# Kernel tuning notes

Measured on AMD Instinct MI355X. Metric: run time of the kernel, lower is better.

## Reference

```python
"""One inference step of a Hymba-style hybrid streaming encoder (DEPTH layers).

Each layer has one pre-RMSNorm mixer sub-layer. A single combined input projection
produces, from the normalised residual, columns partitioned between two parallel
head groups:
  group A (8 heads x 64): chunked attention over the own chunk + previous 8 chunks
           (CHUNK=64, 576-key band) with a learned per-head bias indexed by clipped
           relative distance (streaming Conformer / U2 style);
  group B (8 heads x 64): forgetting attention (FoX): softmax logits plus
           sum_{s<j<=t} log sigmoid(w_f.x_j + b_f), per-frame causal, no other
           positional encoding, swept in 128-query blocks.
Each group also gets a SiLU gate path of its own width (Mamba-style widening) that
multiplies the group output; both gated outputs are concatenated and sent through
one output projection, added to the residual. A final RMSNorm follows the stack.

Inputs:
  x_prompt      (BATCH, SEQ, D_MODEL)            first frames of new streams (pos 0..SEQ-1)
  x_sample      (DEC_BATCH, DEC_SEQ, D_MODEL)    next frames of running streams (pos PAST_LEN..)
  cache_a_k/v   (DEPTH, DEC_BATCH, LA, H_A, HEAD_DIM)  LA = min(8*CHUNK, PAST_LEN) newest rows
  cache_b_k/v   (DEPTH, DEC_BATCH, PAST_LEN, H_B, HEAD_DIM)
  cache_b_logf  (DEPTH, DEC_BATCH, PAST_LEN, H_B)   per-row, per-head log forget value
  weights: norm_gain (DEPTH,D), w_in (DEPTH,D,D_IN), b_forget (DEPTH,H_B),
           rel_bias (DEPTH,H_A,2*MAX_REL+1), w_out (DEPTH,D_MIX,D), final_gain (D,)
Output tuple:
  (y_prompt (BATCH,SEQ,D), y_sample (DEC_BATCH,DEC_SEQ,D),
   new_a_k_prompt, new_a_v_prompt (DEPTH,BATCH,min(8*CHUNK,SEQ),H_A,HEAD_DIM),
   new_b_k_prompt, new_b_v_prompt (DEPTH,BATCH,SEQ,H_B,HEAD_DIM),
   new_b_logf_prompt (DEPTH,BATCH,SEQ,H_B),
   new_a_k_sample, new_a_v_sample (DEPTH,DEC_BATCH,DEC_SEQ,H_A,HEAD_DIM),
   new_b_k_sample, new_b_v_sample (DEPTH,DEC_BATCH,DEC_SEQ,H_B,HEAD_DIM),
   new_b_logf_sample (DEPTH,DEC_BATCH,DEC_SEQ,H_B))
"""
import jax, jax.numpy as jnp
from jax import lax
import numpy as np


D_MODEL = 1024
BATCH = 32
SEQ = 2048
DEPTH = 1
DEC_BATCH = 8
DEC_SEQ = 32
PAST_LEN = 2048

CHUNK = 64
N_LEFT_CHUNKS = 8
LEFT_WINDOW = N_LEFT_CHUNKS * CHUNK
BAND = LEFT_WINDOW + CHUNK
HEAD_DIM = 64
D_MIX = D_MODEL
D_A = D_MIX // 2
D_B = D_MIX - D_A
H_A = D_A // HEAD_DIM
H_B = D_B // HEAD_DIM
MAX_REL = 128
N_REL = 2 * MAX_REL + 1
Q_BLOCK = 128
RMS_EPS = 1e-6
MASK_VALUE = -1e30
IN_SIZES = [D_A, D_A, D_A, D_A, D_B, D_B, D_B, D_B, H_B]
D_IN = sum(IN_SIZES)
IN_SPLITS = [int(s) for s in np.cumsum(IN_SIZES)[:-1]]


def rmsnorm(x, g):
    xf = x.astype(jnp.float32)
    y = xf * lax.rsqrt(jnp.mean(xf * xf, axis=-1, keepdims=True) + RMS_EPS)
    return (y * g.astype(jnp.float32)).astype(x.dtype)


def project(h, w_in, b_f):
    """Single combined input projection, columns partitioned among the head groups."""
    B, S, _ = h.shape
    z = jnp.einsum('bsd,de->bse', h, w_in)
    qa, ka, va, ga, qb, kb, vb, gb, zf = jnp.split(z, IN_SPLITS, axis=-1)
    heads_a = lambda t: t.reshape(B, S, H_A, HEAD_DIM)
    heads_b = lambda t: t.reshape(B, S, H_B, HEAD_DIM)
    logf = jax.nn.log_sigmoid(zf.astype(jnp.float32) + b_f.astype(jnp.float32))
    return heads_a(qa), heads_a(ka), heads_a(va), ga, heads_b(qb), heads_b(kb), heads_b(vb), gb, logf


def rel_bias_lookup(rel_bias, rel):
    idx = jnp.clip(rel, -MAX_REL, MAX_REL) + MAX_REL
    return rel_bias[:, idx].astype(jnp.float32)


def band_attend(q, k, v, bias, valid):
    s = jnp.einsum('bqhd,bkhd->bhqk', q, k).astype(jnp.float32) * (HEAD_DIM ** -0.5) + bias[None]
    s = jnp.where(valid[None, None], s, MASK_VALUE)
    p = jax.nn.softmax(s, axis=-1)
    return jnp.einsum('bhqk,bkhd->bqhd', p.astype(v.dtype), v)


def forget_attend(q, k, v, cq, ck, valid):
    s = jnp.einsum('bqhd,bkhd->bhqk', q, k).astype(jnp.float32) * (HEAD_DIM ** -0.5)
    s = s + jnp.transpose(cq, (0, 2, 1))[..., :, None] - jnp.transpose(ck, (0, 2, 1))[..., None, :]
    s = jnp.where(valid[None, None], s, MASK_VALUE)
    p = jax.nn.softmax(s, axis=-1)
    return jnp.einsum('bhqk,bkhd->bqhd', p.astype(v.dtype), v)


def chunk_attn_prompt(q, k, v, rel_bias):
    """Group A, no history: each chunk attends to its gathered 9-chunk key band."""
    B, S, H, D = q.shape
    nc = S // CHUNK
    pad = ((0, 0), (LEFT_WINDOW, 0), (0, 0), (0, 0))
    kp = jnp.pad(k, pad)
    vp = jnp.pad(v, pad)
    qc = jnp.swapaxes(q.reshape(B, nc, CHUNK, H, D), 0, 1)
    i = jnp.arange(CHUNK)[:, None]
    j = jnp.arange(BAND)[None, :]
    bias = rel_bias_lookup(rel_bias, i + LEFT_WINDOW - j)

    def one_chunk(args):
        n, qn = args
        kn = lax.dynamic_slice_in_dim(kp, n * CHUNK, BAND, axis=1)
        vn = lax.dynamic_slice_in_dim(vp, n * CHUNK, BAND, axis=1)
        valid = (n * CHUNK - LEFT_WINDOW + j) >= 0
        return band_attend(qn, kn, vn, bias, valid)

    out = lax.map(one_chunk, (jnp.arange(nc), qc))
    return jnp.swapaxes(out, 0, 1).reshape(B, S, H, D)


def chunk_attn_sample(q, k, v, cache_k, cache_v, rel_bias):
    """Group A, new chunk starting at PAST_LEN: reads cached band rows + own chunk."""
    T = q.shape[1]
    L = cache_k.shape[1]
    kc = jnp.concatenate([cache_k.astype(k.dtype), k], axis=1)
    vc = jnp.concatenate([cache_v.astype(v.dtype), v], axis=1)
    rel = jnp.arange(T)[:, None] + L - jnp.arange(L + T)[None, :]
    bias = rel_bias_lookup(rel_bias, rel)
    valid = jnp.ones((T, L + T), dtype=bool)
    return band_attend(q, kc, vc, bias, valid)


def forget_attn_prompt(q, k, v, logf):
    """Group B, no history: per-frame causal FoX attention in 128-query blocks."""
    B, S, H, D = q.shape
    nb = S // Q_BLOCK
    c = jnp.cumsum(logf, axis=1)
    qb = jnp.swapaxes(q.reshape(B, nb, Q_BLOCK, H, D), 0, 1)
    cb = jnp.swapaxes(c.reshape(B, nb, Q_BLOCK, H), 0, 1)
    kpos = jnp.arange(S)

    def one_block(args):
        n, qn, cn = args
        qpos = n * Q_BLOCK + jnp.arange(Q_BLOCK)
        valid = kpos[None, :] <= qpos[:, None]
        return forget_attend(qn, k, v, cn, c, valid)

    out = lax.map(one_block, (jnp.arange(nb), qb, cb))
    return jnp.swapaxes(out, 0, 1).reshape(B, S, H, D)


def forget_attn_sample(q, k, v, logf, cache_k, cache_v, cache_logf):
    """Group B with the full cached past (positions 0..PAST_LEN-1)."""
    T = q.shape[1]
    P = cache_k.shape[1]
    kc = jnp.concatenate([cache_k.astype(k.dtype), k], axis=1)
    vc = jnp.concatenate([cache_v.astype(v.dtype), v], axis=1)
    c = jnp.cumsum(jnp.concatenate([cache_logf.astype(jnp.float32), logf], axis=1), axis=1)
    cq = c[:, P:]
    valid = jnp.arange(P + T)[None, :] <= (P + jnp.arange(T))[:, None]
    return forget_attend(q, kc, vc, cq, c, valid)


def merge_out(oa, ga, ob, gb, w_out):
    B, S = oa.shape[:2]
    ya = oa.reshape(B, S, D_A) * jax.nn.silu(ga)
    yb = ob.reshape(B, S, D_B) * jax.nn.silu(gb)
    return jnp.einsum('bse,ed->bsd', jnp.concatenate([ya, yb], axis=-1), w_out)


def setup_inputs(seed: int = 0) -> dict:
    key = jax.random.key(seed)
    ks = jax.random.split(key, 16)
    la = min(LEFT_WINDOW, PAST_LEN)
    f32 = jnp.float32
    return {
        "x_prompt": jax.random.normal(ks[0], (BATCH, SEQ, D_MODEL), f32),
        "x_sample": jax.random.normal(ks[1], (DEC_BATCH, DEC_SEQ, D_MODEL), f32),
        "cache_a_k": jax.random.normal(ks[2], (DEPTH, DEC_BATCH, la, H_A, HEAD_DIM), f32),
        "cache_a_v": jax.random.normal(ks[3], (DEPTH, DEC_BATCH, la, H_A, HEAD_DIM), f32),
        "cache_b_k": jax.random.normal(ks[4], (DEPTH, DEC_BATCH, PAST_LEN, H_B, HEAD_DIM), f32),
        "cache_b_v": jax.random.normal(ks[5], (DEPTH, DEC_BATCH, PAST_LEN, H_B, HEAD_DIM), f32),
        "cache_b_logf": jax.nn.log_sigmoid(1.0 + 0.5 * jax.random.normal(ks[6], (DEPTH, DEC_BATCH, PAST_LEN, H_B), f32)),
        "norm_gain": 1.0 + 0.01 * jax.random.normal(ks[7], (DEPTH, D_MODEL), f32),
        "w_in": jax.random.normal(ks[8], (DEPTH, D_MODEL, D_IN), f32) * D_MODEL ** -0.5,
        "b_forget": 1.0 + 0.1 * jax.random.normal(ks[9], (DEPTH, H_B), f32),
        "rel_bias": 0.1 * jax.random.normal(ks[10], (DEPTH, H_A, N_REL), f32),
        "w_out": jax.random.normal(ks[11], (DEPTH, D_MIX, D_MODEL), f32) * D_MIX ** -0.5,
        "final_gain": 1.0 + 0.01 * jax.random.normal(ks[12], (D_MODEL,), f32),
    }


def reference(x_prompt, x_sample, cache_a_k, cache_a_v, cache_b_k, cache_b_v, cache_b_logf,
              norm_gain, w_in, b_forget, rel_bias, w_out, final_gain):
    xp = x_prompt
    xs = x_sample
    a_k_p, a_v_p, b_k_p, b_v_p, b_f_p = [], [], [], [], []
    a_k_s, a_v_s, b_k_s, b_v_s, b_f_s = [], [], [], [], []
    keep_a = min(LEFT_WINDOW, xp.shape[1])
    for l in range(DEPTH):
        hp = rmsnorm(xp, norm_gain[l])
        qa, ka, va, ga, qb, kb, vb, gb, logf = project(hp, w_in[l], b_forget[l])
        oa = chunk_attn_prompt(qa, ka, va, rel_bias[l])
        ob = forget_attn_prompt(qb, kb, vb, logf)
        xp = xp + merge_out(oa, ga, ob, gb, w_out[l])
        a_k_p.append(ka[:, -keep_a:])
        a_v_p.append(va[:, -keep_a:])
        b_k_p.append(kb)
        b_v_p.append(vb)
        b_f_p.append(logf)

        hs = rmsnorm(xs, norm_gain[l])
        qa, ka, va, ga, qb, kb, vb, gb, logf = project(hs, w_in[l], b_forget[l])
        oa = chunk_attn_sample(qa, ka, va, cache_a_k[l], cache_a_v[l], rel_bias[l])
        ob = forget_attn_sample(qb, kb, vb, logf, cache_b_k[l], cache_b_v[l], cache_b_logf[l])
        xs = xs + merge_out(oa, ga, ob, gb, w_out[l])
        a_k_s.append(ka)
        a_v_s.append(va)
        b_k_s.append(kb)
        b_v_s.append(vb)
        b_f_s.append(logf)

    y_prompt = rmsnorm(xp, final_gain)
    y_sample = rmsnorm(xs, final_gain)
    return (y_prompt, y_sample,
            jnp.stack(a_k_p), jnp.stack(a_v_p), jnp.stack(b_k_p), jnp.stack(b_v_p), jnp.stack(b_f_p),
            jnp.stack(a_k_s), jnp.stack(a_v_s), jnp.stack(b_k_s), jnp.stack(b_v_s), jnp.stack(b_f_s))
```

## Files before the change

### kernel.hip

```cpp
#include <hip/hip_runtime.h>
#include <hip/hip_cooperative_groups.h>
#include <cstdio>
#include <cstdint>
namespace cg = cooperative_groups;
namespace pg8 {
#define PG8_LAS __attribute__((address_space(3)))
typedef unsigned short bf16_t;
typedef short bf16x8 __attribute__((ext_vector_type(8)));
typedef float f32x4 __attribute__((ext_vector_type(4)));
typedef unsigned u32x4 __attribute__((ext_vector_type(4)));
constexpr int BM = 256, BK = 64, HALF = 128, HTB = HALF * BK * 2  , STAGE_BYTES = 8 * HTB, NXCD = 8, WGM = 8;

__host__ __device__ __forceinline__ int lds_byte(int r, int c) { const int st = (r >> 4) * 2 + (c >> 5), rr = r & 15, cc = c & 31, ob = rr * 64 + cc * 2; return st * 1024 + (ob ^ (((ob >> 9) & 1) << 5)); }
__host__ __device__ __forceinline__ void stage_rc(int b, int& R, int& C) { const int st = b / 1024, sb = b % 1024, swz = sb ^ (((sb >> 9) & 1) << 5); R = (st >> 1) * 16 + swz / 64; C = (st & 1) * 32 + (swz % 64) / 2; }
__host__ __device__ __forceinline__ int perm32(int rho) { const int n = rho >> 4, i = rho & 15; return 8 * (i >> 2) + 4 * n + (i & 3); }

struct Unit { int pm, pn; };
struct Gemm { const bf16_t* A; const bf16_t* Bt; int M, N, K; };

struct StaticOrder {
    int nM, nN, nwg, G, c;
    __host__ __device__ void init(int M, int N, int G_, int c_) { nM = M / BM; nN = N / BM; nwg = nM * nN; G = G_; c = c_; }
    __host__ __device__ bool next(int i, Unit& u) const {
        const long L = (long)i * G + c; if (L >= nwg) return false;
// ... 151 lines not shown
constexpr size_t O_BKS = O_AVS + (size_t)MS * 512;
constexpr size_t O_BVS = O_BKS + (size_t)MS * 512;
constexpr size_t O_LFS = O_BVS + (size_t)MS * 512;
constexpr size_t O_END = O_LFS + (size_t)MS * 8;

constexpr size_t MiB = 1u << 20;
constexpr size_t WS_WIN = 0, WS_WOUT = 8 * MiB, WS_C2P = 10 * MiB, WS_C2S = 12 * MiB, WS_PS = 13 * MiB, WS_BAR = 13 * MiB, BAR_BYTES = 16384;
constexpr size_t WS_KAS = 18 * MiB, WS_VAS = 23 * MiB, WS_KBS = 28 * MiB, WS_VBS = 45 * MiB;
constexpr size_t WS_H = 64 * MiB;
constexpr size_t WS_SEG = 200 * MiB, SEG_STRIDE = 66 * MiB;
constexpr size_t WS_END = WS_SEG + 8 * SEG_STRIDE;
static_assert((size_t)33 * 8 * 2048 * 64 * 2 <= SEG_STRIDE && (size_t)MT * 1024 * 2 <= WS_SEG - WS_H && (size_t)MT * 64 <= WS_KAS - WS_PS, "ws map");
static_assert((size_t)NSB * LAS_LEN * 512 * 2 <= 5 * MiB && (size_t)NSB * LBS_LEN * 512 * 2 <= 17 * MiB, "ws map");

constexpr int LDS_BYTES = 147456;

struct Params {
    const float* xp; const float* xs; const float* cak; const float* cav; const float* cbk; const float* cbv; const float* cblf;
    const float* gain; const float* win; const float* bfg; const float* relb; const float* wout; const float* fgain;
    float* out; unsigned char* ws;
};

__device__ __forceinline__ float wave_sum(float v) {
#pragma unroll
    for (int o = 1; o < 64; o <<= 1) v += __shfl_xor(v, o);
    return v;
}
typedef float f32x2_t __attribute__((ext_vector_type(2))); typedef __bf16 bf16x2_t __attribute__((ext_vector_type(2)));
__device__ __forceinline__ unsigned pk2(float lo, float hi) { f32x2_t v = {lo, hi}; bf16x2_t b = __builtin_convertvector(v, bf16x2_t); return __builtin_bit_cast(unsigned, b); }
__device__ __forceinline__ float bf_lo(unsigned w) { return __uint_as_float(w << 16); }
__device__ __forceinline__ float bf_hi(unsigned w) { return __uint_as_float(w & 0xffff0000u); }

struct EpiProj {
    static constexpr bool PERM = true, AFTER_DRAIN = false;
    unsigned char* ws; float* out;
    __device__ __forceinline__ void operator()(const pg8::f32x4 (&acc)[2][2][4][2], const pg8::Unit& u, int wr, int wc, int fr, int fq) const {
        const int seg = u.pn >> 1, kind = seg & 3, grp = seg >> 2;
        const bool smp = (u.pm == MP / 256);
        const bool kv = (kind == 1 || kind == 2);
        const int colw = (u.pn & 1) * 256 + wc * 32 + 8 * fq;
        bf16_t* bbase = (bf16_t*)(ws + WS_SEG + (size_t)seg * SEG_STRIDE);
        int sL = 0, sP = 0;
        if (smp && kv) {
            if (grp == 0) { bbase = (bf16_t*)(ws + (kind == 1 ? WS_KAS : WS_VAS)); sL = LAS_LEN; sP = LAC; }
            else          { bbase = (bf16_t*)(ws + (kind == 1 ? WS_KBS : WS_VBS)); sL = LBS_LEN; sP = PAST; }
        }
        float* fdst = nullptr; unsigned frow0 = 0;
        if (kv) {
            if (smp) { fdst = out + (grp == 0 ? (kind == 1 ? O_AKS : O_AVS) : (kind == 1 ? O_BKS : O_BVS)); }
            else if (grp == 1) { fdst = out + (kind == 1 ? O_BKP : O_BVP); frow0 = (unsigned)u.pm * 256u; }
            else if ((u.pm & 7) >= 6) { fdst = out + (kind == 1 ? O_AKP : O_AVP); frow0 = (unsigned)(u.pm >> 3) * 512u + (unsigned)((u.pm & 7) - 6) * 256u; }
        }
        const int hd0 = (u.pn & 1) * 4 + (wc >> 1), dcol = (wc & 1) * 32 + 8 * fq;
        const unsigned bat = (unsigned)(u.pm >> 3), t0 = (unsigned)(u.pm & 7) * 256u;
#pragma unroll
        for (int ai = 0; ai < 2; ++ai)
#pragma unroll
            for (int m = 0; m < 4; ++m) {
                const int rt = ai * 128 + wr * 64 + m * 16 + fr;
#pragma unroll
                for (int bj = 0; bj < 2; ++bj) {
                    const unsigned head = (unsigned)(hd0 + 2 * bj);
                    const unsigned bidx = sL ? ((((unsigned)(rt >> 5) * 8u + head) * (unsigned)sL + (unsigned)(sP + (rt & 31))) * 64u + (unsigned)dcol)
                                             : (((bat * 8u + head) * 2048u + t0 + (unsigned)rt) * 64u + (unsigned)dcol);
                    pg8::f32x4 v0 = acc[ai][bj][m][0], v1 = acc[ai][bj][m][1];
                    if (fdst) { float* fp = fdst + ((frow0 + (unsigned)rt) * 512u + (unsigned)(colw + bj * 128)); *(pg8::f32x4*)fp = v0; *(pg8::f32x4*)(fp + 4) = v1; }
                    if (kind == 0) { v0 = v0 * QSCALE; v1 = v1 * QSCALE; }
                    else if (kind == 3) {
#pragma unroll
                        for (int e = 0; e < 4; ++e) {
                            v0[e] = v0[e] * __builtin_amdgcn_rcpf(1.0f + __builtin_amdgcn_exp2f(-LOG2E * v0[e]));
                            v1[e] = v1[e] * __builtin_amdgcn_rcpf(1.0f + __builtin_amdgcn_exp2f(-LOG2E * v1[e]));
                        }
                    }
                    pg8::u32x4 w; w.x = pk2(v0[0], v0[1]); w.y = pk2(v0[2], v0[3]); w.z = pk2(v1[0], v1[1]); w.w = pk2(v1[2], v1[3]);
                    *(pg8::u32x4*)(bbase + bidx) = w;
                }
            }
    }
};

struct EpiOut {
    static constexpr bool PERM = true, AFTER_DRAIN = false;
    bf16_t* mo;
    __device__ __forceinline__ void operator()(const pg8::f32x4 (&acc)[2][2][4][2], const pg8::Unit& u, int wr, int wc, int fr, int fq) const {
        const unsigned c0 = (unsigned)(u.pn * 256 + wc * 32 + 8 * fq);
#pragma unroll
        for (int ai = 0; ai < 2; ++ai)
#pragma unroll
            for (int m = 0; m < 4; ++m) {
                const unsigned grow = (unsigned)u.pm * 256u + (unsigned)(ai * 128 + wr * 64 + m * 16 + fr);
#pragma unroll
                for (int bj = 0; bj < 2; ++bj) {
                    const pg8::f32x4 v0 = acc[ai][bj][m][0], v1 = acc[ai][bj][m][1];
                    pg8::u32x4 w; w.x = pk2(v0[0], v0[1]); w.y = pk2(v0[2], v0[3]); w.z = pk2(v1[0], v1[1]); w.w = pk2(v1[2], v1[3]);
                    *(pg8::u32x4*)(mo + (grow * 1024u + c0 + (unsigned)(bj * 128))) = w;
                }
            }
    }
};

template <class F>
__device__ __forceinline__ void mini_gemm64(const bf16_t* __restrict__ A, const bf16_t* __restrict__ Bt, int wave, int lane, F&& epi) {
    const int fr = lane & 15, fq = lane >> 4;
    const bf16_t* ap = A + (size_t)(16 * (wave >> 1) + fr) * 1024 + 8 * fq;
    const bf16_t* b0 = Bt + (size_t)(32 * (wave & 1) + fr) * 1024 + 8 * fq;
    const bf16_t* b1 = b0 + 16 * 1024;
    f32x4 acc0 = {0.f, 0.f, 0.f, 0.f}, acc1 = {0.f, 0.f, 0.f, 0.f};
#pragma unroll 8
    for (int ks = 0; ks < 32; ++ks) {
        const bf16x8 a = *(const bf16x8*)(ap + ks * 32), x0 = *(const bf16x8*)(b0 + ks * 32), x1 = *(const bf16x8*)(b1 + ks * 32);
        acc0 = __builtin_amdgcn_mfma_f32_16x16x32_bf16(x0, a, acc0, 0, 0, 0);
        acc1 = __builtin_amdgcn_mfma_f32_16x16x32_bf16(x1, a, acc1, 0, 0, 0);
    }
    const int row = 16 * (wave >> 1) + fr, col = 32 * (wave & 1) + 4 * fq;
    epi(row, col, acc0); epi(row, col + 16, acc1);
}

__device__ __forceinline__ void p0_transpose_item(const float* W, int ldw, int ncols, int K, bf16_t* WT, LAS float* scr, int item, int lane) {
    const int nblk = ncols / 32, kb = item / nblk, nb = item % nblk, k0 = 64 * kb, n0 = 32 * nb;
#pragma unroll 8
    for (int i = 0; i < 32; ++i) { const int kk = 2 * i + (lane >> 5); scr[kk * 33 + (lane & 31)] = W[(size_t)(k0 + kk) * ldw + n0 + (lane & 31)]; }
    asm volatile("s_waitcnt lgkmcnt(0)" ::: "memory");
    const int c = lane & 7;
#pragma unroll
    for (int j = 0; j < 4; ++j) { const int n = (lane >> 3) + 8 * j; const LAS float* s = scr + (8 * c) * 33 + n;
        u32x4 o; o.x = pk2(s[0 * 33], s[1 * 33]); o.y = pk2(s[2 * 33], s[3 * 33]); o.z = pk2(s[4 * 33], s[5 * 33]); o.w = pk2(s[6 * 33], s[7 * 33]);
        *(u32x4*)(WT + (size_t)(n0 + n) * K + k0 + 8 * c) = o; }
    asm volatile("s_waitcnt lgkmcnt(0)" ::: "memory");
}

__device__ __forceinline__ void conv_chunk(const float* src, bf16_t* dst, int c, int pshift, int L) {
    const int row = c >> 6, col8 = c & 63, b = row >> pshift, pos = row & ((1 << pshift) - 1);
    const f32x4 a = *(const f32x4*)(src + (size_t)c * 8), d = *(const f32x4*)(src + (size_t)c * 8 + 4);
    u32x4 o; o.x = pk2(a[0], a[1]); o.y = pk2(a[2], a[3]); o.z = pk2(d[0], d[1]); o.w = pk2(d[2], d[3]);
    *(u32x4*)(dst + (((size_t)(b * 8 + (col8 >> 3)) * L + pos) * 64 + (col8 & 7) * 8)) = o;
}

__device__ __forceinline__ void phase0(const Params& P, LAS unsigned char* lds, int tid, int lane, int wave) {
    const int G = gridDim.x, gw = blockIdx.x * 8 + wave, NGW = G * 8;
    bf16_t* Win_t = (bf16_t*)(P.ws + WS_WIN); bf16_t* Wout_t = (bf16_t*)(P.ws + WS_WOUT); bf16_t* H = (bf16_t*)(P.ws + WS_H);
    LAS float* wfL = (LAS float*)(lds + 69632);
    for (int i = tid; i < 1024 * 8; i += 512) wfL[i] = P.win[(size_t)(i >> 3) * DIN + 4096 + (i & 7)];
    LAS float* scr = (LAS float*)(lds + wave * 8704);
    for (int it = gw; it < 2048 + 512; it += NGW) {
        if (it < 2048) p0_transpose_item(P.win, DIN, 4096, 1024, Win_t, scr, it, lane);
        else p0_transpose_item(P.wout, 1024, 1024, 1024, Wout_t, scr, it - 2048, lane);
    }
    __syncthreads();
    f32x4 g4[4];
#pragma unroll
    for (int j = 0; j < 4; ++j) g4[j] = *(const f32x4*)(P.gain + 4 * lane + 256 * j);
    const float bfv = P.bfg[lane & 7];
    for (int m = gw; m < MT; m += NGW) {
        const float* xrow = (m < MP) ? P.xp + (size_t)m * 1024 : P.xs + (size_t)(m - MP) * 1024;
        f32x4 v[4]; float ss = 0.f;
#pragma unroll
        for (int j = 0; j < 4; ++j) { v[j] = *(const f32x4*)(xrow + 4 * lane + 256 * j); ss += (v[j][0] * v[j][0] + v[j][1] * v[j][1]) + (v[j][2] * v[j][2] + v[j][3] * v[j][3]); }
        ss = wave_sum(ss);
        const float rstd = 1.0f / sqrtf(ss * (1.0f / 1024.0f) + RMS_EPS);
        float z0 = 0.f, z1 = 0.f, z2 = 0.f, z3 = 0.f, z4 = 0.f, z5 = 0.f, z6 = 0.f, z7 = 0.f;
#pragma unroll
        for (int j = 0; j < 4; ++j) {
            const f32x4 hv = v[j] * rstd * g4[j];
            u32x2 w; w.x = pk2(hv[0], hv[1]); w.y = pk2(hv[2], hv[3]);
            *(u32x2*)(H + (size_t)m * 1024 + 4 * lane + 256 * j) = w;
#pragma unroll
            for (int e = 0; e < 4; ++e) {
                const int k = 4 * lane + 256 * j + e;
                const f32x4 w0 = *(const LAS f32x4*)(wfL + k * 8), w1 = *(const LAS f32x4*)(wfL + k * 8 + 4);
                z0 += hv[e] * w0[0]; z1 += hv[e] * w0[1]; z2 += hv[e] * w0[2]; z3 += hv[e] * w0[3];
                z4 += hv[e] * w1[0]; z5 += hv[e] * w1[1]; z6 += hv[e] * w1[2]; z7 += hv[e] * w1[3];
            }
        }
        z0 = wave_sum(z0); z1 = wave_sum(z1); z2 = wave_sum(z2); z3 = wave_sum(z3); z4 = wave_sum(z4); z5 = wave_sum(z5); z6 = wave_sum(z6); z7 = wave_sum(z7);
        float zs = z0; zs = (lane == 1) ? z1 : zs; zs = (lane == 2) ? z2 : zs; zs = (lane == 3) ? z3 : zs; zs = (lane == 4) ? z4 : zs; zs = (lane == 5) ? z5 : zs; zs = (lane == 6) ? z6 : zs; zs = (lane == 7) ? z7 : zs;
        if (lane < 8) {
            const float t = zs + bfv;
            const float lf = fminf(t, 0.f) - log1pf(expf(-fabsf(t)));
            if (m < MP) P.out[O_LFP + (size_t)m * 8 + lane] = lf; else P.out[O_LFS + (size_t)(m - MP) * 8 + lane] = lf;
        }
    }
    const int gt = blockIdx.x * 512 + tid, NT = G * 512;
    for (int c = gt; c < NSB * LAC * 64; c += NT) { conv_chunk(P.cak, (bf16_t*)(P.ws + WS_KAS), c, 9, LAS_LEN); conv_chunk(P.cav, (bf16_t*)(P.ws + WS_VAS), c, 9, LAS_LEN); }
    for (int c = gt; c < NSB * PAST * 64; c += NT) { conv_chunk(P.cbk, (bf16_t*)(P.ws + WS_KBS), c, 11, LBS_LEN); conv_chunk(P.cbv, (bf16_t*)(P.ws + WS_VBS), c, 11, LBS_LEN); }
}

template <int PER, class LD>
__device__ __forceinline__ void block_cumsum(int n, LD load, float* dst, LAS float* red, int tid) {
    const int lane = tid & 63, w = tid >> 6;
    float v[PER]; float run = 0.f;
#pragma unroll
    for (int e = 0; e < PER; ++e) { const int t = tid * PER + e; const float x = (t < n) ? load(t) : 0.f; run += x; v[e] = run; }
    float inc = run;
#pragma unroll
    for (int o = 1; o < 64; o <<= 1) { const float y = __shfl_up(inc, o); if (lane >= o) inc += y; }
    if (lane == 63) red[w] = inc;
    __syncthreads();
    float off = inc - run;
#pragma unroll
    for (int i = 0; i < 8; ++i) off += (i < w) ? red[i] : 0.f;
#pragma unroll
    for (int e = 0; e < PER; ++e) { const int t = tid * PER + e; if (t < n) dst[t] = (v[e] + off) * LOG2E; }
    __syncthreads();
}

namespace att {
constexpr float THR = 8.0f;
__device__ __forceinline__ int crow(int r, int hi) { return (r & 3) + 8 * (r >> 2) + 4 * hi; }
__device__ __forceinline__ float xhalf_max(float m) {
    auto rr = __builtin_amdgcn_permlane32_swap(__float_as_uint(m), __float_as_uint(m), false, false);
    return fmaxf(__uint_as_float(rr[0]), __uint_as_float(rr[1]));
}
__device__ __forceinline__ float xhalf_sum(float m) {
    auto rr = __builtin_amdgcn_permlane32_swap(__float_as_uint(m), __float_as_uint(m), false, false);
    return __uint_as_float(rr[0]) + __uint_as_float(rr[1]);
}
struct St { float m, l; f32x16 o0, o1; };
__device__ __forceinline__ void st_init(St& S) {
    S.m = 0.f; S.l = 0.f;
#pragma unroll
    for (int r = 0; r < 16; ++r) { S.o0[r] = 0.f; S.o1[r] = 0.f; }
}

template <int MODE>
__device__ __forceinline__ void step(St& S, const bf16x8 (&qf)[4], int kb, int qpos0, bool diag, bool first, float cq, float cfar, const LAS float* tab,
                                     const LAS unsigned char* kimg, unsigned vaddr, int r32, int hi) {
    bf16x8 kf[4];
#pragma unroll
    for (int d0 = 0; d0 < 4; ++d0) kf[d0] = *(const LAS bf16x8*)(kimg + r32 * 128 + (((d0 * 2 + hi) ^ ((r32 >> 1) & 7)) << 4));
    f32x16 s;
    if (MODE == 1) {
        const float nm = cq - S.m;
#pragma unroll
        for (int g = 0; g < 4; ++g) { const f32x4 ck = *(const LAS f32x4*)(tab + kb * 32 + 8 * g + 4 * hi);
#pragma unroll
            for (int e = 0; e < 4; ++e) s[4 * g + e] = nm - ck[e]; }
    } else {
        if (qpos0 - (kb * 32 + 31) >= 128) {
            const float c = cfar - S.m;
#pragma unroll
            for (int r = 0; r < 16; ++r) s[r] = c;
        } else {
            const int dd = qpos0 + r32 - kb * 32 + 128;
#pragma unroll
            for (int r = 0; r < 16; ++r) { int idx = dd - crow(r, hi); idx = idx < 0 ? 0 : (idx > 256 ? 256 : idx); s[r] = tab[idx] - S.m; }
        }
    }
#pragma unroll
    for (int d0 = 0; d0 < 4; ++d0) s = __builtin_amdgcn_mfma_f32_32x32x16_bf16(kf[d0], qf[d0], s, 0, 0, 0);
    if (MODE == 1 && diag) {
#pragma unroll
        for (int r = 0; r < 16; ++r) if (crow(r, hi) > r32) s[r] = -1e30f;
    }
    float rm = fmaxf(fmaxf(s[0], s[1]), fmaxf(s[2], s[3]));
#pragma unroll
    for (int r = 4; r < 16; r += 4) rm = fmaxf(rm, fmaxf(fmaxf(s[r], s[r + 1]), fmaxf(s[r + 2], s[r + 3])));
    rm = xhalf_max(rm);
    if (first || __any(rm > THR)) {
        const float dl = first ? rm : fmaxf(rm, 0.f); S.m += dl;
        const float f = first ? 1.0f : __builtin_amdgcn_exp2f(-dl); S.l *= f;
#pragma unroll
        for (int r = 0; r < 16; ++r) { s[r] -= dl; S.o0[r] *= f; S.o1[r] *= f; }
    }
    float ls = 0.f;
#pragma unroll
    for (int r = 0; r < 16; ++r) { s[r] = __builtin_amdgcn_exp2f(s[r]); ls += s[r]; }
    S.l += ls;
    u32x4 pw0, pw1;
    pw0.x = pk2(s[0], s[1]); pw0.y = pk2(s[2], s[3]); pw0.z = pk2(s[4], s[5]); pw0.w = pk2(s[6], s[7]);
    pw1.x = pk2(s[8], s[9]); pw1.y = pk2(s[10], s[11]); pw1.z = pk2(s[12], s[13]); pw1.w = pk2(s[14], s[15]);
    const bf16x8 pf0 = __builtin_bit_cast(bf16x8, pw0), pf1 = __builtin_bit_cast(bf16x8, pw1);
    s16x4 vlo[4], vhi[4];
#define ATT_TR(dst, off) asm volatile("ds_read_b64_tr_b16 %0, %1 offset:%c2" : "=&v"(dst) : "v"(vaddr), "i"(off) : "memory")
    ATT_TR(vlo[0], 0);    ATT_TR(vhi[0], 1024);
    ATT_TR(vlo[1], 2048); ATT_TR(vhi[1], 3072);
    ATT_TR(vlo[2], 512);  ATT_TR(vhi[2], 1536);
    ATT_TR(vlo[3], 2560); ATT_TR(vhi[3], 3584);
#undef ATT_TR
    asm volatile("s_waitcnt lgkmcnt(0)" ::: "memory");
    __builtin_amdgcn_sched_barrier(0);
#define ATT_VF(i) (bf16x8){vlo[i][0], vlo[i][1], vlo[i][2], vlo[i][3], vhi[i][0], vhi[i][1], vhi[i][2], vhi[i][3]}
    S.o0 = __builtin_amdgcn_mfma_f32_32x32x16_bf16(ATT_VF(0), pf0, S.o0, 0, 0, 0);
    S.o0 = __builtin_amdgcn_mfma_f32_32x32x16_bf16(ATT_VF(1), pf1, S.o0, 0, 0, 0);
    S.o1 = __builtin_amdgcn_mfma_f32_32x32x16_bf16(ATT_VF(2), pf0, S.o1, 0, 0, 0);
    S.o1 = __builtin_amdgcn_mfma_f32_32x32x16_bf16(ATT_VF(3), pf1, S.o1, 0, 0, 0);
#undef ATT_VF
}
__device__ __forceinline__ float max3f(float a, float b, float c) { float r; asm("v_max3_f32 %0, %1, %2, %3" : "=v"(r) : "v"(a), "v"(b), "v"(c)); return r; }
template <int MODE>
__device__ __forceinline__ void step64(St& S, const bf16x8 (&qf)[4], int t, int qpos0, bool diag, bool first, float cq, float cfar, const LAS float* tab,
                                       const LAS unsigned char* buf, unsigned vaddr, int r32, int hi) {
    bf16x8 ka[4], kc[4];
#pragma unroll
    for (int d0 = 0; d0 < 4; ++d0) { const int o = r32 * 128 + (((d0 * 2 + hi) ^ ((r32 >> 1) & 7)) << 4); ka[d0] = *(const LAS bf16x8*)(buf + o); kc[d0] = *(const LAS bf16x8*)(buf + 4096 + o); }
    f32x16 sa, sb;
    if (MODE == 1) {
        const float nm = cq - S.m;
#pragma unroll
        for (int g = 0; g < 4; ++g) { const f32x4 c0 = *(const LAS f32x4*)(tab + t * 64 + 8 * g + 4 * hi), c1 = *(const LAS f32x4*)(tab + t * 64 + 32 + 8 * g + 4 * hi);
#pragma unroll
            for (int e = 0; e < 4; ++e) { sa[4 * g + e] = nm - c0[e]; sb[4 * g + e] = nm - c1[e]; } }
    } else {
        if (qpos0 - (t * 64 + 31) >= 128) {
            const float c = cfar - S.m;
#pragma unroll
            for (int r = 0; r < 16; ++r) sa[r] = c;
        } else {
            const int dd = qpos0 + r32 - t * 64 + 128;
#pragma unroll
            for (int r = 0; r < 16; ++r) { int idx = dd - crow(r, hi); idx = idx < 0 ? 0 : (idx > 256 ? 256 : idx); sa[r] = tab[idx] - S.m; }
        }
        if (qpos0 - (t * 64 + 63) >= 128) {
            const float c = cfar - S.m;
#pragma unroll
            for (int r = 0; r < 16; ++r) sb[r] = c;
        } else {
            const int dd = qpos0 + r32 - t * 64 - 32 + 128;
#pragma unroll
            for (int r = 0; r < 16; ++r) { int idx = dd - crow(r, hi); idx = idx < 0 ? 0 : (idx > 256 ? 256 : idx); sb[r] = tab[idx] - S.m; }
        }
    }
#pragma unroll
    for (int d0 = 0; d0 < 4; ++d0) { sa = __builtin_amdgcn_mfma_f32_32x32x16_bf16(ka[d0], qf[d0], sa, 0, 0, 0); sb = __builtin_amdgcn_mfma_f32_32x32x16_bf16(kc[d0], qf[d0], sb, 0, 0, 0); }
    s16x4 vlo[8], vhi[8];
#define ATT_TR(dst, off) asm volatile("ds_read_b64_tr_b16 %0, %1 offset:%c2" : "=&v"(dst) : "v"(vaddr), "i"(off) : "memory")
    ATT_TR(vlo[0], 0);           ATT_TR(vhi[0], 1024);          ATT_TR(vlo[1], 2048);        ATT_TR(vhi[1], 3072);
    ATT_TR(vlo[2], 512);         ATT_TR(vhi[2], 1536);          ATT_TR(vlo[3], 2560);        ATT_TR(vhi[3], 3584);
    ATT_TR(vlo[4], 4096 + 0);    ATT_TR(vhi[4], 4096 + 1024);   ATT_TR(vlo[5], 4096 + 2048); ATT_TR(vhi[5], 4096 + 3072);
    ATT_TR(vlo[6], 4096 + 512);  ATT_TR(vhi[6], 4096 + 1536);   ATT_TR(vlo[7], 4096 + 2560); ATT_TR(vhi[7], 4096 + 3584);
#undef ATT_TR
    if (MODE == 1 && diag) {
        const int qrel = qpos0 - t * 64 + r32;
#pragma unroll
        for (int r = 0; r < 16; ++r) { if (crow(r, hi) > qrel) sa[r] = -1e30f; if (crow(r, hi) + 32 > qrel) sb[r] = -1e30f; }
    }
    float r0 = max3f(sa[0], sa[1], sa[2]), r1 = max3f(sb[0], sb[1], sb[2]);
#pragma unroll
    for (int r = 3; r < 15; r += 2) { r0 = max3f(r0, sa[r], sa[r + 1]); r1 = max3f(r1, sb[r], sb[r + 1]); }
    float rm = max3f(r0, r1, fmaxf(sa[15], sb[15]));
    rm = xhalf_max(rm);
    if (first || __any(rm > THR)) {
        const float dl = first ? rm : fmaxf(rm, 0.f); S.m += dl;
        const float f = first ? 1.0f : __builtin_amdgcn_exp2f(-dl); S.l *= f;
#pragma unroll
        for (int r = 0; r < 16; ++r) { sa[r] -= dl; sb[r] -= dl; S.o0[r] *= f; S.o1[r] *= f; }
    }
    float l0 = 0.f, l1 = 0.f, l2 = 0.f, l3 = 0.f;
#pragma unroll
    for (int r = 0; r < 16; r += 2) { sa[r] = __builtin_amdgcn_exp2f(sa[r]); sa[r + 1] = __builtin_amdgcn_exp2f(sa[r + 1]); sb[r] = __builtin_amdgcn_exp2f(sb[r]); sb[r + 1] = __builtin_amdgcn_exp2f(sb[r + 1]);
        l0 += sa[r]; l1 += sa[r + 1]; l2 += sb[r]; l3 += sb[r + 1]; }
    S.l += (l0 + l1) + (l2 + l3);
    u32x4 pa0, pa1, pb0, pb1;
    pa0.x = pk2(sa[0], sa[1]); pa0.y = pk2(sa[2], sa[3]); pa0.z = pk2(sa[4], sa[5]); pa0.w = pk2(sa[6], sa[7]);
    pa1.x = pk2(sa[8], sa[9]); pa1.y = pk2(sa[10], sa[11]); pa1.z = pk2(sa[12], sa[13]); pa1.w = pk2(sa[14], sa[15]);
    pb0.x = pk2(sb[0], sb[1]); pb0.y = pk2(sb[2], sb[3]); pb0.z = pk2(sb[4], sb[5]); pb0.w = pk2(sb[6], sb[7]);
    pb1.x = pk2(sb[8], sb[9]); pb1.y = pk2(sb[10], sb[11]); pb1.z = pk2(sb[12], sb[13]); pb1.w = pk2(sb[14], sb[15]);
    asm volatile("s_waitcnt lgkmcnt(0)" ::: "memory");
    __builtin_amdgcn_sched_barrier(0);
#define ATT_VF(i) (bf16x8){vlo[i][0], vlo[i][1], vlo[i][2], vlo[i][3], vhi[i][0], vhi[i][1], vhi[i][2], vhi[i][3]}
#define ATT_PF(x) __builtin_bit_cast(bf16x8, x)
    S.o0 = __builtin_amdgcn_mfma_f32_32x32x16_bf16(ATT_VF(0), ATT_PF(pa0), S.o0, 0, 0, 0);
    S.o1 = __builtin_amdgcn_mfma_f32_32x32x16_bf16(ATT_VF(2), ATT_PF(pa0), S.o1, 0, 0, 0);
    S.o0 = __builtin_amdgcn_mfma_f32_32x32x16_bf16(ATT_VF(1), ATT_PF(pa1), S.o0, 0, 0, 0);
    S.o1 = __builtin_amdgcn_mfma_f32_32x32x16_bf16(ATT_VF(3), ATT_PF(pa1), S.o1, 0, 0, 0);
    S.o0 = __builtin_amdgcn_mfma_f32_32x32x16_bf16(ATT_VF(4), ATT_PF(pb0), S.o0, 0, 0, 0);
    S.o1 = __builtin_amdgcn_mfma_f32_32x32x16_bf16(ATT_VF(6), ATT_PF(pb0), S.o1, 0, 0, 0);
    S.o0 = __builtin_amdgcn_mfma_f32_32x32x16_bf16(ATT_VF(5), ATT_PF(pb1), S.o0, 0, 0, 0);
    S.o1 = __builtin_amdgcn_mfma_f32_32x32x16_bf16(ATT_VF(7), ATT_PF(pb1), S.o1, 0, 0, 0);
#undef ATT_VF
#undef ATT_PF
}
__device__ __forceinline__ unsigned v_lane_off(int lane) { return (unsigned)((4 * (lane >> 5) + ((lane & 15) >> 2)) * 64 + ((lane >> 4) & 1) * 32 + (lane & 3) * 8); }

__device__ __forceinline__ void finish(St& S, bf16_t* Yrow, const bf16_t* __restrict__ Grow, LAS unsigned char* ostage, int lane) {
    const int r32 = lane & 31, hi = lane >> 5;
    const float inv = 1.0f / xhalf_sum(S.l);
#pragma unroll
    for (int db = 0; db < 2; ++db)
#pragma unroll
        for (int g = 0; g < 4; ++g) {
            f32x4 v;
#pragma unroll
            for (int e2 = 0; e2 < 4; ++e2) v[e2] = (db ? S.o1[4 * g + e2] : S.o0[4 * g + e2]) * inv;
            *(LAS f32x4*)(ostage + r32 * 272 + (32 * db + 8 * g + 4 * hi) * 4) = v;
        }
    asm volatile("s_waitcnt lgkmcnt(0)" ::: "memory");
#pragma unroll
    for (int i = 0; i < 4; ++i) {
        const int row = i * 8 + (lane >> 3), c8 = lane & 7;
        const f32x4 a = *(const LAS f32x4*)(ostage + row * 272 + c8 * 32), b = *(const LAS f32x4*)(ostage + row * 272 + c8 * 32 + 16);
        const u32x4 gw = *(const u32x4*)(Grow + row * 64 + c8 * 8);
        u32x4 w;
        w.x = pk2(a[0] * bf_lo(gw.x), a[1] * bf_hi(gw.x)); w.y = pk2(a[2] * bf_lo(gw.y), a[3] * bf_hi(gw.y));
        w.z = pk2(b[0] * bf_lo(gw.z), b[1] * bf_hi(gw.z)); w.w = pk2(b[2] * bf_lo(gw.w), b[3] * bf_hi(gw.w));
        *(u32x4*)(Yrow + (size_t)row * 1024 + c8 * 8) = w;
    }
    asm volatile("s_waitcnt lgkmcnt(0)" ::: "memory");
}

__device__ __forceinline__ void glds16(const void* gsrc, unsigned lds_dst) { unsigned keep;
    asm volatile("s_mov_b32 %0, m0\n\ts_mov_b32 m0, %2\n\ts_nop 0\n\tglobal_load_lds_dwordx4 %1, off\n\ts_mov_b32 m0, %0" : "=&s"(keep) : "v"(gsrc), "s"(lds_dst) : "memory"); }

template <int MODE>
__device__ __forceinline__ void super_unit(const bf16_t* __restrict__ Qrow, const bf16_t* __restrict__ Kb, const bf16_t* __restrict__ Vb, int T0, int T1, int t_lo, int t_hi, int qpos0,
                                           const LAS float* tab, bf16_t* Yrow, const bf16_t* __restrict__ Grow, LAS unsigned char* ring, int tid, int lane) {
    asm volatile("" : "+v"(tid)); lane = tid & 63;
    const int r32 = lane & 31, hi = lane >> 5;
    const int w = __builtin_amdgcn_readfirstlane(tid >> 6);
    bf16x8 qf[4];
#pragma unroll
    for (int d0 = 0; d0 < 4; ++d0) qf[d0] = *(const bf16x8*)(Qrow + r32 * 64 + d0 * 16 + hi * 8);
    const int kkey = 8 * w + (lane >> 3), kch = (lane & 7) ^ ((kkey >> 1) & 7);
    const int vkey = 8 * w + ((lane >> 2) & 7), vch = 4 * ((lane >> 5) & 1) + (lane & 3);
    const bf16_t* kg = Kb + kkey * 64 + kch * 8;
    const bf16_t* vg = Vb + vkey * 64 + vch * 8;
    const unsigned ring0 = (unsigned)(unsigned long)ring;
    const unsigned kdst = (unsigned)__builtin_amdgcn_readfirstlane(ring0 + w * 1024), vdst = kdst + 8192;
    const float cq = (MODE == 1) ? tab[qpos0 + r32] : 0.f;
    const float cfar = (MODE == 0) ? tab[256] : 0.f;
    const unsigned vl = v_lane_off(lane);
    St S; st_init(S);
    asm volatile("" :: "v"(qf[0]), "v"(qf[1]), "v"(qf[2]), "v"(qf[3]));
    int s0 = 0, s1 = 16384, s2 = 32768;
    glds16(kg + (size_t)T0 * 4096, kdst + s0); glds16(vg + (size_t)T0 * 4096, vdst + s0);
    if (T0 + 1 < T1) { glds16(kg + (size_t)(T0 + 1) * 4096, kdst + s1); glds16(vg + (size_t)(T0 + 1) * 4096, vdst + s1);
                       asm volatile("s_waitcnt vmcnt(2) lgkmcnt(0)\n\ts_barrier" ::: "memory"); }
    else             { asm volatile("s_waitcnt vmcnt(0) lgkmcnt(0)\n\ts_barrier" ::: "memory"); }
    for (int t = T0; t < T1; ++t) {
        const bool more = (t + 2 < T1);
        if (more) { glds16(kg + (size_t)(t + 2) * 4096, kdst + s2); glds16(vg + (size_t)(t + 2) * 4096, vdst + s2); }
        LAS unsigned char* buf = ring + s0;
        if (t >= t_lo && t < t_hi)
            step64<MODE>(S, qf, t, qpos0, t == t_hi - 1, t == t_lo, cq, cfar, tab, buf, (unsigned)(unsigned long)(buf + 8192) + vl, r32, hi);
        if (more) asm volatile("s_waitcnt vmcnt(2) lgkmcnt(0)\n\ts_barrier" ::: "memory");
        else      asm volatile("s_waitcnt vmcnt(0) lgkmcnt(0)\n\ts_barrier" ::: "memory");
        const int sn = s0; s0 = s1; s1 = s2; s2 = sn;
    }
    finish(S, Yrow, Grow, ring + 49152 + w * 8704, lane);
}

template <int MODE>
__device__ __forceinline__ void split_unit(const bf16_t* __restrict__ Qrow, const bf16_t* __restrict__ Kb, const bf16_t* __restrict__ Vb, int kb0, int kb1, int kdiag, int qpos0,
                                           const LAS float* tab, bf16_t* Yrow, const bf16_t* __restrict__ Grow, LAS unsigned char* stage0, int wave, int lane) {
    asm volatile("" : "+v"(lane));
    const int r32 = lane & 31, hi = lane >> 5;
    LAS unsigned char* st = stage0 + wave * 8704;
    bf16x8 qf[4];
#pragma unroll
    for (int d0 = 0; d0 < 4; ++d0) qf[d0] = *(const bf16x8*)(Qrow + r32 * 64 + d0 * 16 + hi * 8);
    const int skey = lane >> 3, sch = lane & 7;
    const int kwA = skey * 128 + ((sch ^ (skey >> 1)) << 4), kwB = skey * 128 + ((sch ^ ((skey >> 1) + 4)) << 4);
    const int vw0 = 4096 + (sch >> 2) * 512 + skey * 64 + (sch & 3) * 16;
    const bf16_t* kg = Kb + lane * 8;
    const bf16_t* vg = Vb + lane * 8;
    const unsigned vaddr = (unsigned)(unsigned long)(st + 4096) + v_lane_off(lane);
    u32x4 kr[4], vr[4];
#pragma unroll
    for (int i = 0; i < 4; ++i) { kr[i] = *(const u32x4*)(kg + (size_t)(kb0 * 32 + 8 * i) * 64); vr[i] = *(const u32x4*)(vg + (size_t)(kb0 * 32 + 8 * i) * 64); }
    const float cq = (MODE == 1) ? tab[qpos0 + r32] : 0.f;
    const float cfar = (MODE == 0) ? tab[256] : 0.f;
    St S; st_init(S);
    asm volatile("" :: "v"(qf[0]), "v"(qf[1]), "v"(qf[2]), "v"(qf[3]));
    for (int kb = kb0; kb < kb1; ++kb) {
#pragma unroll
        for (int i = 0; i < 4; ++i) { *(LAS u32x4*)(st + ((i & 1) ? kwB : kwA) + i * 1024) = kr[i]; *(LAS u32x4*)(st + vw0 + i * 1024) = vr[i]; }
        if (kb + 1 < kb1) {
#pragma unroll
            for (int i = 0; i < 4; ++i) { kr[i] = *(const u32x4*)(kg + (size_t)((kb + 1) * 32 + 8 * i) * 64); vr[i] = *(const u32x4*)(vg + (size_t)((kb + 1) * 32 + 8 * i) * 64); }
        }
        step<MODE>(S, qf, kb, qpos0, kb == kdiag, kb == kb0, cq, cfar, tab, st, vaddr, r32, hi);
    }
    LAS float* part = (LAS float*)st;
    const float lt = xhalf_sum(S.l);
    part[0 * 64 + lane] = S.m; part[1 * 64 + lane] = lt;
#pragma unroll
    for (int r = 0; r < 16; ++r) { part[(2 + r) * 64 + lane] = S.o0[r]; part[(18 + r) * 64 + lane] = S.o1[r]; }
    __syncthreads();
    {
        const int db = wave & 1, g = wave >> 1;
        float mw[8]; float M = -3.0e38f;
#pragma unroll
        for (int w = 0; w < 8; ++w) { mw[w] = ((const LAS float*)(stage0 + w * 8704))[lane]; M = fmaxf(M, mw[w]); }
        float L = 0.f, a0 = 0.f, a1 = 0.f, a2 = 0.f, a3 = 0.f;
#pragma unroll
        for (int w = 0; w < 8; ++w) {
            const LAS float* pw = (const LAS float*)(stage0 + w * 8704);
            const float sc = __builtin_amdgcn_exp2f(mw[w] - M);
            L += sc * pw[64 + lane];
            const int base = (2 + 16 * db + 4 * g) * 64 + lane;
            a0 += sc * pw[base]; a1 += sc * pw[base + 64]; a2 += sc * pw[base + 128]; a3 += sc * pw[base + 192];
        }
        const float inv = 1.0f / L;
        const int d = 32 * db + 8 * g + 4 * hi;
        const u32x2 gw2 = *(const u32x2*)(Grow + r32 * 64 + d);
        u32x2 wv; wv.x = pk2(a0 * inv * bf_lo(gw2.x), a1 * inv * bf_hi(gw2.x)); wv.y = pk2(a2 * inv * bf_lo(gw2.y), a3 * inv * bf_hi(gw2.y));
        *(u32x2*)(Yrow + (size_t)r32 * 1024 + d) = wv;
    }
    __syncthreads();
}
}

__device__ __forceinline__ void phase2(const Params& P, LAS unsigned char* lds, int tid, int lane, int wave) {
    LAS float* c2p = (LAS float*)(lds);
    LAS float* c2s = (LAS float*)(lds + 8192);
    LAS float* rb2 = (LAS float*)(lds + 8192 + 8448);
    LAS unsigned char* work = lds + 18432;
    for (int vb = blockIdx.x; vb < 256; vb += gridDim.x) {
        const int b = vb >> 3, h = vb & 7;
        __syncthreads();
        {
            const float* C2P = (const float*)(P.ws + WS_C2P); const float* C2S = (const float*)(P.ws + WS_C2S);
            for (int i = tid; i < 2048; i += 512) c2p[i] = C2P[(size_t)vb * 2048 + i];
            if (vb < 64) for (int i = tid; i < LBS_LEN; i += 512) c2s[i] = C2S[(size_t)vb * LBS_LEN + i];
            for (int i = tid; i < NREL; i += 512) rb2[i] = P.relb[h * NREL + i] * LOG2E;
        }
        __syncthreads();
        if (vb < 128) {
            const int mode = vb < 64, bs = (vb & 63) >> 3;
            const size_t qrow = (size_t)MP + bs * NST;
            const int L = mode ? LBS_LEN : LAS_LEN, nb = L / 32;
            const size_t kvo = (size_t)(bs * 8 + h) * L * 64;
            const size_t qgo = ((size_t)(32 * 8 + h) * 2048 + bs * NST) * 64;
            const int kb0 = (wave * nb) >> 3, kb1 = ((wave + 1) * nb) >> 3;
            const bf16_t* Qrow = (const bf16_t*)(P.ws + WS_SEG + (size_t)(mode ? 4 : 0) * SEG_STRIDE) + qgo;
            const bf16_t* Grow = (const bf16_t*)(P.ws + WS_SEG + (size_t)(mode ? 7 : 3) * SEG_STRIDE) + qgo;
            bf16_t* Yrow = (bf16_t*)(P.ws + WS_H) + qrow * 1024 + (mode ? 512 : 0) + h * 64;
            if (mode) att::split_unit<1>(Qrow, (const bf16_t*)(P.ws + WS_KBS) + kvo, (const bf16_t*)(P.ws + WS_VBS) + kvo, kb0, kb1, nb - 1, PAST, c2s, Yrow, Grow, work, wave, lane);
            else      att::split_unit<0>(Qrow, (const bf16_t*)(P.ws + WS_KAS) + kvo, (const bf16_t*)(P.ws + WS_VAS) + kvo, kb0, kb1, -1, LAC, rb2, Yrow, Grow, work, wave, lane);
        }
        for (int it = 0; it < 16; ++it) {
            const int mode = it < 8, u = it & 7;
            const int hc = 8 * u + wave;
            const size_t qrow = (size_t)b * SEQ + hc * 32;
            const size_t ho = (size_t)(b * 8 + h) * 2048 * 64;
            const bf16_t* Qrow = (const bf16_t*)(P.ws + WS_SEG + (size_t)(mode ? 4 : 0) * SEG_STRIDE) + ho + (size_t)hc * 32 * 64;
            const bf16_t* Grow = (const bf16_t*)(P.ws + WS_SEG + (size_t)(mode ? 7 : 3) * SEG_STRIDE) + ho + (size_t)hc * 32 * 64;
            const bf16_t* Kb = (const bf16_t*)(P.ws + WS_SEG + (size_t)(mode ? 5 : 1) * SEG_STRIDE) + ho;
            const bf16_t* Vb = (const bf16_t*)(P.ws + WS_SEG + (size_t)(mode ? 6 : 2) * SEG_STRIDE) + ho;
            bf16_t* Yrow = (bf16_t*)(P.ws + WS_H) + qrow * 1024 + (mode ? 512 : 0) + h * 64;
            if (mode) {
                att::super_unit<1>(Qrow, Kb, Vb, 0, 4 * u + 4, 0, (hc >> 1) + 1, hc * 32, c2p, Yrow, Grow, work, tid, lane);
            } else {
                const int n = hc >> 1, lo = (n - 8) < 0 ? 0 : (n - 8), t0 = (4 * u - 8) < 0 ? 0 : (4 * u - 8);
                att::super_unit<0>(Qrow, Kb, Vb, t0, 4 * u + 4, lo, n + 1, hc * 32, rb2, Yrow, Grow, work, tid, lane);
            }
        }
    }
}

__device__ __forceinline__ void phase4(const Params& P, int lane, int wave) {
    const int gw = blockIdx.x * 8 + wave, NGW = gridDim.x * 8;
    const bf16_t* mo = (const bf16_t*)(P.ws + WS_SEG);
    f32x4 g4[4];
#pragma unroll
    for (int j = 0; j < 4; ++j) g4[j] = *(const f32x4*)(P.fgain + 4 * lane + 256 * j);
    f32x4 v[4]; u32x2 mv[4];
    int m = gw;
    if (m < MT) {
        const float* xrow = (m < MP) ? P.xp + (size_t)m * 1024 : P.xs + (size_t)(m - MP) * 1024;
#pragma unroll
        for (int j = 0; j < 4; ++j) { v[j] = *(const f32x4*)(xrow + 4 * lane + 256 * j); mv[j] = *(const u32x2*)(mo + (size_t)m * 1024 + 4 * lane + 256 * j); }
    }
    for (; m < MT; m += NGW) {
        f32x4 r[4]; float ss = 0.f;
#pragma unroll
        for (int j = 0; j < 4; ++j) {
            r[j][0] = v[j][0] + bf_lo(mv[j].x); r[j][1] = v[j][1] + bf_hi(mv[j].x); r[j][2] = v[j][2] + bf_lo(mv[j].y); r[j][3] = v[j][3] + bf_hi(mv[j].y);
            ss += (r[j][0] * r[j][0] + r[j][1] * r[j][1]) + (r[j][2] * r[j][2] + r[j][3] * r[j][3]);
        }
        const int mn = m + NGW;
        if (mn < MT) {
            const float* xrow = (mn < MP) ? P.xp + (size_t)mn * 1024 : P.xs + (size_t)(mn - MP) * 1024;
#pragma unroll
            for (int j = 0; j < 4; ++j) { v[j] = *(const f32x4*)(xrow + 4 * lane + 256 * j); mv[j] = *(const u32x2*)(mo + (size_t)mn * 1024 + 4 * lane + 256 * j); }
        }
        ss = wave_sum(ss);
        const float rstd = 1.0f / sqrtf(ss * (1.0f / 1024.0f) + RMS_EPS);
        float* row = P.out + (size_t)m * 1024;
#pragma unroll
        for (int j = 0; j < 4; ++j) *(f32x4*)(row + 4 * lane + 256 * j) = r[j] * rstd * g4[j];
    }
}

#define XB_TMO      128
#define XB_XCNT(j)  (256  + 64 * (j))
#define XB_XSUB(j)  (1280 + 64 * (j))
#define XB_XGEN(j)  (2304 + 64 * (j))
#define XB_TOP      3328
#define XB_TOPGEN   3392
#define XCD_BAR_WORDS 3456
// ... 174 lines not shown
```

Measured before the change: 1.372 ms.

## Prefetch next norm row, interleave exp with PV MFMAs, reverse forget-attention tile order

The RMSNorm/forget-gate phase now software-prefetches the next row's activations while the current row is reduced. In the attention step, the row-sum accumulation moves after the PV MFMAs, and sched_group_barriers interleave VALU work with the MFMAs so the matrix unit overlaps the softmax arithmetic. For the forget-attention mode the key-tile sweep is reversed so the diagonal tile is processed first, which sets the running max early and makes rescaling rarer. The reorder changes floating-point summation order and depends on the compiler honouring the scheduling hints.

Measured after the change: 1.329 ms. 1.03x faster.

```diff
diff --git a/kernel.hip b/kernel.hip
--- a/kernel.hip
+++ b/kernel.hip
@@ -327,11 +327,22 @@
 #pragma unroll
     for (int j = 0; j < 4; ++j) g4[j] = *(const f32x4*)(P.gain + 4 * lane + 256 * j);
     const float bfv = P.bfg[lane & 7];
+    f32x4 nv[4];
+    if (gw < MT) {
+        const float* xrow = (gw < MP) ? P.xp + (size_t)gw * 1024 : P.xs + (size_t)(gw - MP) * 1024;
+#pragma unroll
+        for (int j = 0; j < 4; ++j) nv[j] = *(const f32x4*)(xrow + 4 * lane + 256 * j);
+    }
     for (int m = gw; m < MT; m += NGW) {
-        const float* xrow = (m < MP) ? P.xp + (size_t)m * 1024 : P.xs + (size_t)(m - MP) * 1024;
         f32x4 v[4]; float ss = 0.f;
 #pragma unroll
-        for (int j = 0; j < 4; ++j) { v[j] = *(const f32x4*)(xrow + 4 * lane + 256 * j); ss += (v[j][0] * v[j][0] + v[j][1] * v[j][1]) + (v[j][2] * v[j][2] + v[j][3] * v[j][3]); }
+        for (int j = 0; j < 4; ++j) { v[j] = nv[j]; ss += (v[j][0] * v[j][0] + v[j][1] * v[j][1]) + (v[j][2] * v[j][2] + v[j][3] * v[j][3]); }
+        if (m + NGW < MT) {
+            const int mn = m + NGW;
+            const float* xrow = (mn < MP) ? P.xp + (size_t)mn * 1024 : P.xs + (size_t)(mn - MP) * 1024;
+#pragma unroll
+            for (int j = 0; j < 4; ++j) nv[j] = *(const f32x4*)(xrow + 4 * lane + 256 * j);
+        }
         ss = wave_sum(ss);
         const float rstd = 1.0f / sqrtf(ss * (1.0f / 1024.0f) + RMS_EPS);
         float z0 = 0.f, z1 = 0.f, z2 = 0.f, z3 = 0.f, z4 = 0.f, z5 = 0.f, z6 = 0.f, z7 = 0.f;
@@ -521,18 +532,15 @@
 #pragma unroll
         for (int r = 0; r < 16; ++r) { sa[r] -= dl; sb[r] -= dl; S.o0[r] *= f; S.o1[r] *= f; }
     }
-    float l0 = 0.f, l1 = 0.f, l2 = 0.f, l3 = 0.f;
-#pragma unroll
-    for (int r = 0; r < 16; r += 2) { sa[r] = __builtin_amdgcn_exp2f(sa[r]); sa[r + 1] = __builtin_amdgcn_exp2f(sa[r + 1]); sb[r] = __builtin_amdgcn_exp2f(sb[r]); sb[r + 1] = __builtin_amdgcn_exp2f(sb[r + 1]);
-        l0 += sa[r]; l1 += sa[r + 1]; l2 += sb[r]; l3 += sb[r + 1]; }
-    S.l += (l0 + l1) + (l2 + l3);
+#pragma unroll
+    for (int r = 0; r < 16; ++r) { sa[r] = __builtin_amdgcn_exp2f(sa[r]); sb[r] = __builtin_amdgcn_exp2f(sb[r]); }
+    asm volatile("s_waitcnt lgkmcnt(0)" ::: "memory");
+    __builtin_amdgcn_sched_barrier(0);
     u32x4 pa0, pa1, pb0, pb1;
     pa0.x = pk2(sa[0], sa[1]); pa0.y = pk2(sa[2], sa[3]); pa0.z = pk2(sa[4], sa[5]); pa0.w = pk2(sa[6], sa[7]);
     pa1.x = pk2(sa[8], sa[9]); pa1.y = pk2(sa[10], sa[11]); pa1.z = pk2(sa[12], sa[13]); pa1.w = pk2(sa[14], sa[15]);
     pb0.x = pk2(sb[0], sb[1]); pb0.y = pk2(sb[2], sb[3]); pb0.z = pk2(sb[4], sb[5]); pb0.w = pk2(sb[6], sb[7]);
     pb1.x = pk2(sb[8], sb[9]); pb1.y = pk2(sb[10], sb[11]); pb1.z = pk2(sb[12], sb[13]); pb1.w = pk2(sb[14], sb[15]);
-    asm volatile("s_waitcnt lgkmcnt(0)" ::: "memory");
-    __builtin_amdgcn_sched_barrier(0);
 #define ATT_VF(i) (bf16x8){vlo[i][0], vlo[i][1], vlo[i][2], vlo[i][3], vhi[i][0], vhi[i][1], vhi[i][2], vhi[i][3]}
 #define ATT_PF(x) __builtin_bit_cast(bf16x8, x)
     S.o0 = __builtin_amdgcn_mfma_f32_32x32x16_bf16(ATT_VF(0), ATT_PF(pa0), S.o0, 0, 0, 0);
@@ -545,6 +553,13 @@
     S.o1 = __builtin_amdgcn_mfma_f32_32x32x16_bf16(ATT_VF(7), ATT_PF(pb1), S.o1, 0, 0, 0);
 #undef ATT_VF
 #undef ATT_PF
+    float l0 = 0.f, l1 = 0.f, l2 = 0.f, l3 = 0.f;
+#pragma unroll
+    for (int r = 0; r < 16; r += 2) { l0 += sa[r]; l1 += sa[r + 1]; l2 += sb[r]; l3 += sb[r + 1]; }
+    S.l += (l0 + l1) + (l2 + l3);
+    __builtin_amdgcn_sched_group_barrier(0x002, 4, 0);
+#pragma unroll
+    for (int i = 0; i < 8; ++i) { __builtin_amdgcn_sched_group_barrier(0x008, 1, 0); __builtin_amdgcn_sched_group_barrier(0x002, 6, 0); }
 }
 __device__ __forceinline__ unsigned v_lane_off(int lane) { return (unsigned)((4 * (lane >> 5) + ((lane & 15) >> 2)) * 64 + ((lane >> 4) & 1) * 32 + (lane & 3) * 8); }
 
@@ -597,21 +612,25 @@
     const unsigned vl = v_lane_off(lane);
     St S; st_init(S);
     asm volatile("" :: "v"(qf[0]), "v"(qf[1]), "v"(qf[2]), "v"(qf[3]));
+    constexpr bool REV = (MODE == 1);
+#define SU_T(s) (REV ? (T0 + T1 - 1 - (s)) : (s))
     int s0 = 0, s1 = 16384, s2 = 32768;
-    glds16(kg + (size_t)T0 * 4096, kdst + s0); glds16(vg + (size_t)T0 * 4096, vdst + s0);
-    if (T0 + 1 < T1) { glds16(kg + (size_t)(T0 + 1) * 4096, kdst + s1); glds16(vg + (size_t)(T0 + 1) * 4096, vdst + s1);
+    glds16(kg + (size_t)SU_T(T0) * 4096, kdst + s0); glds16(vg + (size_t)SU_T(T0) * 4096, vdst + s0);
+    if (T0 + 1 < T1) { glds16(kg + (size_t)SU_T(T0 + 1) * 4096, kdst + s1); glds16(vg + (size_t)SU_T(T0 + 1) * 4096, vdst + s1);
                        asm volatile("s_waitcnt vmcnt(2) lgkmcnt(0)\n\ts_barrier" ::: "memory"); }
     else             { asm volatile("s_waitcnt vmcnt(0) lgkmcnt(0)\n\ts_barrier" ::: "memory"); }
-    for (int t = T0; t < T1; ++t) {
-        const bool more = (t + 2 < T1);
-        if (more) { glds16(kg + (size_t)(t + 2) * 4096, kdst + s2); glds16(vg + (size_t)(t + 2) * 4096, vdst + s2); }
+    for (int s = T0; s < T1; ++s) {
+        const int t = SU_T(s);
+        const bool more = (s + 2 < T1);
+        if (more) { glds16(kg + (size_t)SU_T(s + 2) * 4096, kdst + s2); glds16(vg + (size_t)SU_T(s + 2) * 4096, vdst + s2); }
         LAS unsigned char* buf = ring + s0;
         if (t >= t_lo && t < t_hi)
-            step64<MODE>(S, qf, t, qpos0, t == t_hi - 1, t == t_lo, cq, cfar, tab, buf, (unsigned)(unsigned long)(buf + 8192) + vl, r32, hi);
+            step64<MODE>(S, qf, t, qpos0, t == t_hi - 1, REV ? (t == t_hi - 1) : (t == t_lo), cq, cfar, tab, buf, (unsigned)(unsigned long)(buf + 8192) + vl, r32, hi);
         if (more) asm volatile("s_waitcnt vmcnt(2) lgkmcnt(0)\n\ts_barrier" ::: "memory");
         else      asm volatile("s_waitcnt vmcnt(0) lgkmcnt(0)\n\ts_barrier" ::: "memory");
         const int sn = s0; s0 = s1; s1 = s2; s2 = sn;
     }
+#undef SU_T
     finish(S, Yrow, Grow, ring + 49152 + w * 8704, lane);
 }
 
```
